# Performance work log

Hardware: AMD Instinct MI355X
Metric: run time of the kernel (lower is better)

## Reference

```python
import math
import jax
import jax.numpy as jnp
from jax import lax

D_MODEL = 1024
BATCH = 2
SEQ = 8192
DEPTH = 2

GRID_W = 64
CTX_LEN = 256
EPS = 1e-6
ROPE_BASE = 10000.0
N_MOD = 9

A_HEADS = 4
A_QK = 32
A_V = 2 * A_QK
A_QCOLS = A_HEADS * 2 * A_QK
A_COLS = 2 * A_QCOLS + A_HEADS * A_V
A_SCALE = A_QK ** -0.5
Q_BLOCK = 128

B_HEADS = 4
B_KV_HEADS = 2
B_DIM = 64
WINDOW = 128
BLOCK = 128
B_QCOLS = B_HEADS * B_DIM
B_KCOLS = B_KV_HEADS * B_DIM
B_COLS = B_QCOLS + 2 * B_KCOLS
B_SCALE = B_DIM ** -0.5

C_HEADS = 8
C_HEAD_DIM = 64
C_INNER = C_HEADS * C_HEAD_DIM
C_GROUPS = 2
C_STATE = 64
C_CONV = 5
CHUNK = 128
C_XBC = C_INNER + 2 * C_GROUPS * C_STATE
C_COLS = C_INNER + C_XBC + 2 * C_HEADS

IN_COLS = A_COLS + B_COLS + C_COLS
MIX_WIDTH = A_HEADS * A_V + B_HEADS * B_DIM + C_INNER
D_FF = 2816


def rms_norm(x, w):
    xf = x.astype(jnp.float32)
    y = xf * lax.rsqrt(jnp.mean(xf * xf, axis=-1, keepdims=True) + EPS)
    return (y * w.astype(jnp.float32)).astype(x.dtype)


def modulate(h, shift, scale):
    return h * (1 + scale) + shift


def adaln_chunks(mod):
    m = mod.reshape(-1, 1, N_MOD, D_MODEL)
    return [m[:, :, i] for i in range(N_MOD)]


def swiglu(h, w13, w2):
    g, u = jnp.split(h @ w13, 2, axis=-1)
    return (jax.nn.silu(g) * u) @ w2


def axial_rope_tables(seq_len, dim):
    rows = seq_len // GRID_W
    row = jnp.repeat(jnp.arange(rows, dtype=jnp.float32), GRID_W)
    col = jnp.tile(jnp.arange(GRID_W, dtype=jnp.float32), rows)
    quarter = dim // 4
    inv_freq = ROPE_BASE ** (-jnp.arange(quarter, dtype=jnp.float32) / quarter)
    ar = row[:, None] * inv_freq
    ac = col[:, None] * inv_freq
    ang = jnp.concatenate([ar, ar, ac, ac], axis=-1)
    return jnp.cos(ang), jnp.sin(ang)


def axial_rope(x, cos, sin):
    d = x.shape[-1]
    half, quarter = d // 2, d // 4

    def rot(u):
        return jnp.concatenate([-u[..., quarter:], u[..., :quarter]], axis=-1)

    xr = jnp.concatenate([rot(x[..., :half]), rot(x[..., half:])], axis=-1)
    shape = (1, x.shape[1]) + (1,) * (x.ndim - 3) + (d,)
    return x * cos.reshape(shape).astype(x.dtype) + xr * sin.reshape(shape).astype(x.dtype)


def diff_heads(p, qn, kn):
    b, t = p.shape[:2]
    q = rms_norm(p[..., :A_QCOLS].reshape(b, t, A_HEADS, 2, A_QK), qn)
    k = rms_norm(p[..., A_QCOLS:2 * A_QCOLS].reshape(b, t, A_HEADS, 2, A_QK), kn)
    v = p[..., 2 * A_QCOLS:].reshape(b, t, A_HEADS, A_V)
    return q, k, v


def diff_attend(q, k, v, lam, lam_init, subln):
    s = jnp.einsum('bqhcd,bkhcd->bhcqk', q, k).astype(jnp.float32) * A_SCALE
    p = jax.nn.softmax(s, axis=-1)
    a = p[:, :, 0] - lam * p[:, :, 1]
    o = jnp.einsum('bhqk,bkhd->bqhd', a.astype(v.dtype), v)
    return rms_norm(o, subln) * (1.0 - lam_init)


def diff_attend_latent(q, k_all, v_all, lam, lam_init, subln):
    b, s = q.shape[:2]
    nb = s // Q_BLOCK
    qb = jnp.moveaxis(q.reshape((b, nb, Q_BLOCK) + q.shape[2:]), 1, 0)
    ob = lax.map(lambda qi: diff_attend(qi, k_all, v_all, lam, lam_init, subln), qb)
    return jnp.moveaxis(ob, 0, 1).reshape(b, s, A_HEADS * A_V)


def gqa_heads(p, qn, kn):
    b, t = p.shape[:2]
    q = rms_norm(p[..., :B_QCOLS].reshape(b, t, B_HEADS, B_DIM), qn)
    k = rms_norm(p[..., B_QCOLS:B_QCOLS + B_KCOLS].reshape(b, t, B_KV_HEADS, B_DIM), kn)
    v = p[..., B_QCOLS + B_KCOLS:].reshape(b, t, B_KV_HEADS, B_DIM)
    return q, k, v


def window_attend_latent(q, k, v, k_ctx, v_ctx, sink):
    b, s, hq, d = q.shape
    g = hq // B_KV_HEADS
    nb = s // BLOCK
    qb = q.reshape(b, nb, BLOCK, B_KV_HEADS, g, d)
    pad = ((0, 0), (BLOCK, BLOCK), (0, 0), (0, 0))
    kp = jnp.pad(k, pad).reshape(b, nb + 2, BLOCK, B_KV_HEADS, d)
    vp = jnp.pad(v, pad).reshape(b, nb + 2, BLOCK, B_KV_HEADS, d)
    kw = jnp.concatenate([kp[:, :-2], kp[:, 1:-1], kp[:, 2:]], axis=2)
    vw = jnp.concatenate([vp[:, :-2], vp[:, 1:-1], vp[:, 2:]], axis=2)
    s_win = jnp.einsum('bnqhgd,bnkhd->bnhgqk', qb, kw).astype(jnp.float32) * B_SCALE
    qpos = jnp.arange(nb)[:, None] * BLOCK + jnp.arange(BLOCK)[None, :]
    kpos = (jnp.arange(nb)[:, None] - 1) * BLOCK + jnp.arange(3 * BLOCK)[None, :]
    valid = ((jnp.abs(kpos[:, None, :] - qpos[:, :, None]) <= WINDOW)
             & (kpos >= 0)[:, None, :] & (kpos < s)[:, None, :])
    s_win = jnp.where(valid[None, :, None, None], s_win, -jnp.inf)
    s_ctx = jnp.einsum('bnqhgd,bkhd->bnhgqk', qb, k_ctx).astype(jnp.float32) * B_SCALE
    sink_col = jnp.broadcast_to(sink.reshape(1, 1, B_KV_HEADS, g, 1, 1).astype(jnp.float32),
                                s_win.shape[:-1] + (1,))
    p = jax.nn.softmax(jnp.concatenate([s_win, s_ctx, sink_col], axis=-1), axis=-1)
    nw, nc = 3 * BLOCK, k_ctx.shape[1]
    p_win = p[..., :nw].astype(v.dtype)
    p_ctx = p[..., nw:nw + nc].astype(v.dtype)
    o = (jnp.einsum('bnhgqk,bnkhd->bnqhgd', p_win, vw)
         + jnp.einsum('bnhgqk,bkhd->bnqhgd', p_ctx, v_ctx))
    return o.reshape(b, s, hq * d)


def sink_attend_ctx(q, k, v, sink):
    b, t, hq, d = q.shape
    g = hq // B_KV_HEADS
    qg = q.reshape(b, t, B_KV_HEADS, g, d)
    s = jnp.einsum('bqhgd,bkhd->bhgqk', qg, k).astype(jnp.float32) * B_SCALE
    sink_col = jnp.broadcast_to(sink.reshape(1, B_KV_HEADS, g, 1, 1).astype(jnp.float32), s.shape[:-1] + (1,))
    p = jax.nn.softmax(jnp.concatenate([s, sink_col], axis=-1), axis=-1)[..., :-1]
    o = jnp.einsum('bhgqk,bkhd->bqhgd', p.astype(v.dtype), v)
    return o.reshape(b, t, hq * d)


def conv_centred(u, w, bias):
    ch = u.shape[-1]
    y = lax.conv_general_dilated(u, w.reshape(C_CONV, 1, ch).astype(u.dtype), window_strides=(1,),
                                 padding=[(C_CONV // 2, C_CONV // 2)],
                                 dimension_numbers=('NWC', 'WIO', 'NWC'), feature_group_count=ch)
    return jax.nn.silu(y + bias.astype(u.dtype))


def ssm_inputs(p, conv_w, conv_b):
    b, t = p.shape[:2]
    z = p[..., :C_INNER]
    xbc = conv_centred(p[..., C_INNER:C_INNER + C_XBC], conv_w, conv_b)
    xs = xbc[..., :C_INNER].reshape(b, t, C_HEADS, C_HEAD_DIM)
    bm = xbc[..., C_INNER:C_INNER + C_GROUPS * C_STATE].reshape(b, t, C_GROUPS, C_STATE)
    cm = xbc[..., C_INNER + C_GROUPS * C_STATE:].reshape(b, t, C_GROUPS, C_STATE)
    dt_raw = p[..., C_INNER + C_XBC:].reshape(b, t, 2, C_HEADS)
    return z, xs, bm, cm, dt_raw


def segsum(a):
    t = a.shape[-1]
    rep = jnp.broadcast_to(a[..., :, None], a.shape + (t,))
    cs = jnp.cumsum(jnp.where(jnp.tril(jnp.ones((t, t), bool), -1), rep, 0.0), axis=-2)
    return jnp.where(jnp.tril(jnp.ones((t, t), bool)), cs, -jnp.inf)


def ssd_scan(x, dt, A, bm, cm, init):
    b, t, h, pdim = x.shape
    g, n = bm.shape[2], bm.shape[3]
    r = h // g
    nc = t // CHUNK
    f32 = jnp.float32
    xdt = (x.astype(f32) * dt[..., None]).reshape(b, nc, CHUNK, g, r, pdim)
    a = jnp.moveaxis((dt * A).reshape(b, nc, CHUNK, g, r), 2, -1)
    a_cs = jnp.cumsum(a, axis=-1)
    bc = bm.astype(f32).reshape(b, nc, CHUNK, g, n)
    cc = cm.astype(f32).reshape(b, nc, CHUNK, g, n)
    decay_in = jnp.exp(segsum(a))
    cb = jnp.einsum('bclgn,bcsgn->bcgls', cc, bc)
    y_diag = jnp.einsum('bcgls,bcgrls,bcsgrp->bclgrp', cb, decay_in, xdt)
    decay_to_end = jnp.exp(a_cs[..., -1:] - a_cs)
    states = jnp.einsum('bclgn,bcgrl,bclgrp->bcgrpn', bc, decay_to_end, xdt)
    states = jnp.concatenate([init[:, None].astype(f32), states], axis=1)
    chunk_a = jnp.pad(jnp.moveaxis(a_cs[..., -1], 1, -1), ((0, 0), (0, 0), (0, 0), (1, 0)))
    decay_chunk = jnp.exp(segsum(chunk_a))
    new_states = jnp.einsum('bgrzc,bcgrpn->bzgrpn', decay_chunk, states)
    y_off = jnp.einsum('bclgn,bcgrpn,bcgrl->bclgrp', cc, new_states[:, :-1], jnp.exp(a_cs))
    y = (y_diag + y_off).reshape(b, t, h, pdim).astype(x.dtype)
    return y, new_states[:, -1]


def bidir_ssd(xs_c, b_c, c_c, dtr_c, xs_l, b_l, c_l, dtr_l, dt_bias, a_log):
    bsz = xs_l.shape[0]
    init = jnp.zeros((bsz, C_GROUPS, C_HEADS // C_GROUPS, C_HEAD_DIM, C_STATE), jnp.float32)
    y_ctx, y_lat = [], []
    for direction in range(2):
        if direction == 0:
            flip = lambda u: u
        else:
            flip = lambda u: jnp.flip(u, axis=1)
        A = -jnp.exp(a_log[direction].astype(jnp.float32))
        dt_c = jax.nn.softplus(dtr_c[..., direction, :].astype(jnp.float32) + dt_bias[direction].astype(jnp.float32))
        dt_l = jax.nn.softplus(dtr_l[..., direction, :].astype(jnp.float32) + dt_bias[direction].astype(jnp.float32))
        yc, h_ctx = ssd_scan(flip(xs_c), flip(dt_c), A, flip(b_c), flip(c_c), init)
        yl, _ = ssd_scan(flip(xs_l), flip(dt_l), A, flip(b_l), flip(c_l), h_ctx)
        y_ctx.append(flip(yc))
        y_lat.append(flip(yl))
    return y_ctx[0] + y_ctx[1], y_lat[0] + y_lat[1]


def ssm_output(y, xs, z, d_skip, gnorm):
    b, t = y.shape[:2]
    y = (y + d_skip[:, None].astype(y.dtype) * xs).reshape(b, t, C_INNER) * jax.nn.silu(z)
    y = rms_norm(y.reshape(b, t, C_GROUPS, C_INNER // C_GROUPS), gnorm.reshape(C_GROUPS, C_INNER // C_GROUPS))
    return y.reshape(b, t, C_INNER)


def hybrid_mixer(h_ctx, h_lat, cos_a, sin_a, cos_b, sin_b, w_in, qn_a, kn_a, lam, lam_init, subln_a,
                 qn_b, kn_b, sink_b, conv_w, conv_b, dt_bias, a_log, d_skip, gnorm_c, with_ctx_out):
# ... rest of the reference not shown
```

## Files before the change

### kernel.hip

```cpp
#include <hip/hip_runtime.h>
#include <hip/hip_cooperative_groups.h>
#include <cstdio>
namespace cg = cooperative_groups;

typedef __attribute__((ext_vector_type(8))) short bf16x8;
typedef __attribute__((ext_vector_type(4))) short s16x4;
typedef __attribute__((ext_vector_type(16))) float f32x16;
typedef __attribute__((ext_vector_type(2))) float f32x2;
typedef __attribute__((ext_vector_type(2))) __bf16 bf16x2_t;
typedef unsigned short u16;
typedef __attribute__((ext_vector_type(4))) unsigned u32x4;
#define DI __device__ __forceinline__
#define MFMA32(a, b, c) __builtin_amdgcn_mfma_f32_32x32x16_bf16((a), (b), (c), 0, 0, 0)

constexpr int TB = 8448, TR = 16896, DM = 1024, DFF = 2816, PST = 2560, NCTX = 256;
constexpr float LOG2E = 1.4426950408889634f;
constexpr float EPS = 1e-6f;

constexpr size_t al256(size_t x) { return (x + 255) & ~(size_t)255; }
constexpr size_t OFF_XC = 0;
constexpr size_t OFF_H = al256(OFF_XC + (size_t)512 * 1024 * 4);
constexpr size_t OFF_R1 = al256(OFF_H + (size_t)TR * 1024 * 2);
constexpr size_t OFF_DTRAW = al256(OFF_R1 + (size_t)TR * DFF * 2);
constexpr size_t OFF_QA = al256(OFF_DTRAW + (size_t)TR * 16 * 4);
// ... 80 lines not shown
#pragma unroll
    for (unsigned j = 0; j < 16; ++j) { const unsigned c = xb_ld(&bar[XB_XCNT(j)]); sum += c; cnt += (c > 0u) ? 1u : 0u; mine = (j == x) ? c : mine; }
    if (sum == G) break;
    __builtin_amdgcn_s_sleep(1);
    if ((++sp & 255u) == 0u) { if (xb_ld(&bar[XB_TMO])) break; if (sp > XB_SPIN_CAP) { atomicAdd(&bar[XB_TMO], 1u); break; } }
  }
  nloc = mine > 0u ? mine : 1u; nx = cnt > 0u ? cnt : 1u;
}
DI void xcd_barrier(const XcdBarrier& b) {
  asm volatile("s_waitcnt vmcnt(0)" ::: "memory");
  __syncthreads();
  if (threadIdx.x == 0) {
    unsigned* bar = b.bar;
    __builtin_amdgcn_s_waitcnt(0);
    unsigned nloc = b.st[0], nx = b.st[1];
    if (nloc == 0u) { xcd_barrier_complete(bar, b.x, nloc, nx); b.st[0] = nloc; b.st[1] = nx; }
    const unsigned old = xb_add(&bar[XB_XSUB(b.x)], 1u);
    const unsigned gen = old / nloc;
    if (old + 1u == (gen + 1u) * nloc) {
      __builtin_amdgcn_fence(__ATOMIC_RELEASE, "agent");
      asm volatile("s_waitcnt vmcnt(0)" ::: "memory");
      const unsigned og = xb_add(&bar[XB_TOP], 1u);
      const unsigned tg = og / nx;
      if (og + 1u == (tg + 1u) * nx) xb_add(&bar[XB_TOPGEN], 1u);
      else XB_SPIN(xb_ld(&bar[XB_TOPGEN]) == tg, bar);
      __builtin_amdgcn_fence(__ATOMIC_ACQUIRE, "agent");
      xb_add(&bar[XB_XGEN(b.x)], 1u);
      asm volatile("s_waitcnt vmcnt(0)" ::: "memory");
    } else {
      XB_SPIN(xb_ld(&bar[XB_XGEN(b.x)]) == gen, bar);
      __builtin_amdgcn_fence(__ATOMIC_ACQUIRE, "agent");
      asm volatile("s_waitcnt vmcnt(0)" ::: "memory");
    }
  }
  __syncthreads();
}

DI void convert_tile(const float* __restrict__ src, u16* __restrict__ dst, int K, int N, int ntn, int idx, bool swiglu_perm, char* smem) {
  float* tile = (float*)smem;
  const int t = opq(threadIdx.x);
  const int kt = idx / ntn, nt = idx % ntn, k0 = kt * 64, n0 = nt * 64;
  {
    const int col = t & 63, r0 = t >> 6;
    const int n = n0 + col;
    float vv[16];
#pragma unroll
    for (int q = 0; q < 16; ++q) vv[q] = (n < N) ? __builtin_nontemporal_load(&src[(size_t)(k0 + r0 + 4 * q) * N + n]) : 0.0f;
#pragma unroll
    for (int q = 0; q < 16; ++q) tile[col * 65 + r0 + 4 * q] = vv[q];
  }
  __syncthreads();
  {
    const int kp = t & 31, nn0 = t >> 5;
#pragma unroll
    for (int j = 0; j < 8; ++j) {
      const int nn = nn0 + 8 * j, n = n0 + nn;
      int np = n;
      if (swiglu_perm) {
        if (n < DFF) np = (n >> 5) * 64 + (n & 31);
        else { int jj = n - DFF; np = (jj >> 5) * 64 + 32 + (jj & 31); }
      }
      unsigned v = pk2(tile[nn * 65 + 2 * kp], tile[nn * 65 + 2 * kp + 1]);
      *(unsigned*)(dst + (size_t)np * K + k0 + 2 * kp) = v;
    }
  }
  __syncthreads();
}

constexpr int CV_T0 = 1408, CV_T1 = CV_T0 + 704, CV_T2 = CV_T1 + 672, CV_T3 = CV_T2 + 256, CV_T4 = CV_T3 + 1408, CV_T5 = CV_T4 + 704;

DI void convert_item(const Params& p, int l, int idx, char* smem) {
  if (idx < CV_T0) convert_tile(p.in[7] + (size_t)l * 1024 * 5632, (u16*)(p.ws + OFF_W13A), 1024, 5632, 88, idx, true, smem);
  else if (idx < CV_T1) convert_tile(p.in[8] + (size_t)l * 2816 * 1024, (u16*)(p.ws + OFF_W2A), 2816, 1024, 16, idx - CV_T0, false, smem);
  else if (idx < CV_T2) convert_tile(p.in[10] + (size_t)l * 1024 * 2576, (u16*)(p.ws + OFF_WIN), 1024, 2576, 42, idx - CV_T1, false, smem);
  else if (idx < CV_T3) convert_tile(p.in[11] + (size_t)l * 1024 * 1024, (u16*)(p.ws + OFF_WOUT), 1024, 1024, 16, idx - CV_T2, false, smem);
  else if (idx < CV_T4) convert_tile(p.in[29] + (size_t)l * 1024 * 5632, (u16*)(p.ws + OFF_W13B), 1024, 5632, 88, idx - CV_T3, true, smem);
  else convert_tile(p.in[30] + (size_t)l * 2816 * 1024, (u16*)(p.ws + OFF_W2B), 2816, 1024, 16, idx - CV_T4, false, smem);
}

DI void mods_item(const Params& p, int idx, char* smem) {
  float* sv = (float*)smem;
  float* red = sv + 3072;
  const int t = opq(threadIdx.x);
  const int l = idx / 288, n0 = (idx % 288) * 32;
  for (int e = t; e < 3072; e += 256) {
    int v = e >> 10, k = e & 1023;
    float xv = (v < 2) ? p.in[1][v * 1024 + k] : p.in[3][k];
    sv[e] = fsilu(xv);
  }
  __syncthreads();
  const int c = t & 31, kg = t >> 5;
  const float* w = p.in[4] + (size_t)l * 1024 * 9216 + n0 + c;
  float a0 = 0.f, a1 = 0.f, a2 = 0.f;
#pragma unroll 32
  for (int k = kg * 128; k < kg * 128 + 128; ++k) {
    float wv = __builtin_nontemporal_load(&w[(size_t)k * 9216]);
    a0 += sv[k] * wv; a1 += sv[1024 + k] * wv; a2 += sv[2048 + k] * wv;
  }
  red[(kg * 3 + 0) * 32 + c] = a0; red[(kg * 3 + 1) * 32 + c] = a1; red[(kg * 3 + 2) * 32 + c] = a2;
  __syncthreads();
  if (t < 96) {
    int v = t >> 5, cc = t & 31;
    float s = p.in[5][l * 9216 + n0 + cc];
#pragma unroll
    for (int g = 0; g < 8; ++g) s += red[(g * 3 + v) * 32 + cc];
    ((float*)(p.ws + OFF_MODS))[(l * 3 + v) * 9216 + n0 + cc] = s;
  }
  __syncthreads();
}

DI void misc_item(const Params& p) {
  const int t_ = opq(threadIdx.x);
  if (t_ < 2) {
    const int l = t_;
    float s1 = 0.f, s2 = 0.f, mqa = 0.f, mka = 0.f;
    for (int i = 0; i < 32; ++i) {
      s1 += p.in[14][l * 32 + i] * p.in[15][l * 32 + i];
      s2 += p.in[16][l * 32 + i] * p.in[17][l * 32 + i];
      mqa = fmaxf(mqa, fabsf(p.in[12][l * 32 + i]));
      mka = fmaxf(mka, fabsf(p.in[13][l * 32 + i]));
    }
    float mqb = 0.f, mkb = 0.f;
    for (int i = 0; i < 64; ++i) {
      mqb = fmaxf(mqb, fabsf(p.in[19][l * 64 + i]));
      mkb = fmaxf(mkb, fabsf(p.in[20][l * 64 + i]));
    }
    float lam_init = 0.8f - 0.6f * expf(-0.3f * (float)l);
    float* m = (float*)(p.ws + OFF_MISC);
    m[l * 4 + 0] = expf(s1) - expf(s2) + lam_init;
    m[l * 4 + 1] = lam_init;
    m[l * 4 + 2] = 32.0f * mqa * mka * 0.17677669529663687f * LOG2E * 1.01f;
    m[l * 4 + 3] = 64.0f * mqb * mkb * 0.125f * LOG2E * 1.01f;
  }
}

DI void normmod_phase(const Params& p, int l, int which, int bid, int nb) {
  const float* nw = p.in[which == 0 ? 6 : (which == 1 ? 9 : 28)] + l * DM;
  const int t_ = opq(threadIdx.x);
  const int wave = t_ >> 6, lane = t_ & 63;
  u16* H = (u16*)(p.ws + OFF_H);
  const bool from_input = (l == 0 && which == 0);
  for (int R = bid * 4 + wave; R < TR; R += nb * 4) {
    const int b = R / TB, i = R % TB;
    const bool isctx = i < NCTX;
    const float* src = from_input ? input_row(p, b, i) : stream_row(p, b, i);
    const float* mod = (const float*)(p.ws + OFF_MODS) + (size_t)(l * 3 + (isctx ? 2 : b)) * 9216;
    const float* shift = mod + (which * 3) * DM;
    const float* scale = mod + (which * 3 + 1) * DM;
    float4 v[4];
    float ss = 0.f;
#pragma unroll
    for (int j = 0; j < 4; ++j) {
      v[j] = ((const float4*)src)[lane + 64 * j];
      ss += v[j].x * v[j].x + v[j].y * v[j].y + v[j].z * v[j].z + v[j].w * v[j].w;
    }
    ss = wave_sum(ss);
    const float rinv = rsqrtf(ss * (1.0f / DM) + EPS);
    if (from_input) {
      float* dstrow = stream_row(p, b, i);
#pragma unroll
      for (int j = 0; j < 4; ++j) ((float4*)dstrow)[lane + 64 * j] = v[j];
    }
#pragma unroll
    for (int j = 0; j < 4; ++j) {
      const int c4 = lane + 64 * j;
      float4 w4 = ((const float4*)nw)[c4], sh = ((const float4*)shift)[c4], sc = ((const float4*)scale)[c4];
      float y0 = v[j].x * rinv * w4.x * (1.0f + sc.x) + sh.x;
      float y1 = v[j].y * rinv * w4.y * (1.0f + sc.y) + sh.y;
      float y2 = v[j].z * rinv * w4.z * (1.0f + sc.z) + sh.z;
      float y3 = v[j].w * rinv * w4.w * (1.0f + sc.w) + sh.w;
      uint2 o; o.x = pk2(y0, y1); o.y = pk2(y2, y3);
      *(uint2*)(H + (size_t)R * DM + c4 * 4) = o;
    }
  }
}

constexpr int G_LD = 40, G_STAGE = 384 * G_LD;
DI void gemm_gload(u32x4 (&ra)[4], u32x4 (&rb)[2], const u16* __restrict__ Agt, const u16* __restrict__ Bgt, int K, int kt) {
#pragma unroll
  for (int j = 0; j < 4; ++j) ra[j] = *(const u32x4*)(Agt + (size_t)(64 * j) * K + kt * 32);
#pragma unroll
  for (int j = 0; j < 2; ++j) rb[j] = *(const u32x4*)(Bgt + (size_t)(64 * j) * K + kt * 32);
}
DI void gemm_sstore(const u32x4 (&ra)[4], const u32x4 (&rb)[2], u16* sAt, u16* sBt) {
#pragma unroll
  for (int j = 0; j < 4; ++j) *(u32x4*)(sAt + 64 * j * G_LD) = ra[j];
#pragma unroll
  for (int j = 0; j < 2; ++j) *(u32x4*)(sBt + 64 * j * G_LD) = rb[j];
}
template <bool SWAP>
DI void gemm_compute(f32x16 (&acc)[4][2], const u16* a_, const u16* b_, int wm, int wn, int r, int hh) {
#pragma unroll
  for (int kk = 0; kk < 2; ++kk) {
    bf16x8 af[4], bfr[2];
#pragma unroll
    for (int mi = 0; mi < 4; ++mi) af[mi] = *(const bf16x8*)(a_ + (wm * 128 + mi * 32 + r) * G_LD + kk * 16 + hh * 8);
#pragma unroll
    for (int ni = 0; ni < 2; ++ni) bfr[ni] = *(const bf16x8*)(b_ + (wn * 64 + ni * 32 + r) * G_LD + kk * 16 + hh * 8);
#pragma unroll
    for (int mi = 0; mi < 4; ++mi)
#pragma unroll
      for (int ni = 0; ni < 2; ++ni) acc[mi][ni] = SWAP ? MFMA32(bfr[ni], af[mi], acc[mi][ni]) : MFMA32(af[mi], bfr[ni], acc[mi][ni]);
  }
  __builtin_amdgcn_iglp_opt(0);
}
template <bool SWAP>
DI void gemm_tile_kloop(f32x16 (&acc)[4][2], const u16* __restrict__ A, const u16* __restrict__ Bt, int K, int mt, int nt, int k0, int k1,
                        char* smem, int t, int wm, int wn, int r, int hh) {
#pragma unroll
  for (int a = 0; a < 4; ++a)
#pragma unroll
    for (int c = 0; c < 2; ++c)
#pragma unroll
      for (int i = 0; i < 16; ++i) acc[a][c][i] = 0.f;
  u16* sm = (u16*)smem;
  const int lrow = t >> 2, lkc = (t & 3) * 8;
  const u16* Agt = A + (size_t)(mt * 256 + lrow) * K + lkc;
  const u16* Bgt = Bt + (size_t)(nt * 128 + lrow) * K + lkc;
  u16* sAt = sm + lrow * G_LD + lkc;
  u16* sBt = sm + 256 * G_LD + lrow * G_LD + lkc;
  u32x4 ra0[4], rb0[2], ra1[4], rb1[2];
  gemm_gload(ra0, rb0, Agt, Bgt, K, k0);
  gemm_sstore(ra0, rb0, sAt, sBt);
  gemm_gload(ra1, rb1, Agt, Bgt, K, k0 + 1);
  __syncthreads();
  for (int kt = k0; kt < k1; kt += 2) {
    gemm_compute<SWAP>(acc, sm, sm + 256 * G_LD, wm, wn, r, hh);
    gemm_sstore(ra1, rb1, sAt + G_STAGE, sBt + G_STAGE);
    gemm_gload(ra0, rb0, Agt, Bgt, K, min(kt + 2, k1 - 1));
    __syncthreads();
    gemm_compute<SWAP>(acc, sm + G_STAGE, sm + G_STAGE + 256 * G_LD, wm, wn, r, hh);
    gemm_sstore(ra0, rb0, sAt, sBt);
    gemm_gload(ra1, rb1, Agt, Bgt, K, min(kt + 3, k1 - 1));
    __syncthreads();
  }
}

DI void gemm_tile_kloop_pf(f32x16 (&acc)[4][2], const u16* __restrict__ A, const u16* __restrict__ Bt, int K, int mt, int nt, int nk,
                           char* smem, int t, int wm, int wn, int r, int hh, u32x4 (&ra0)[4], u32x4 (&rb0)[2]) {
#pragma unroll
  for (int a = 0; a < 4; ++a)
#pragma unroll
    for (int c = 0; c < 2; ++c)
#pragma unroll
      for (int i = 0; i < 16; ++i) acc[a][c][i] = 0.f;
  u16* sm = (u16*)smem;
  const int lrow = t >> 2, lkc = (t & 3) * 8;
  const u16* Agt = A + (size_t)(mt * 256 + lrow) * K + lkc;
  const u16* Bgt = Bt + (size_t)(nt * 128 + lrow) * K + lkc;
  u16* sAt = sm + lrow * G_LD + lkc;
  u16* sBt = sm + 256 * G_LD + lrow * G_LD + lkc;
  u32x4 ra1[4], rb1[2];
  gemm_sstore(ra0, rb0, sAt, sBt);
  gemm_gload(ra1, rb1, Agt, Bgt, K, 1);
  __syncthreads();
  for (int kt = 0; kt < nk; kt += 2) {
    gemm_compute<false>(acc, sm, sm + 256 * G_LD, wm, wn, r, hh);
    gemm_sstore(ra1, rb1, sAt + G_STAGE, sBt + G_STAGE);
    gemm_gload(ra0, rb0, Agt, Bgt, K, min(kt + 2, nk - 1));
    __syncthreads();
    gemm_compute<false>(acc, sm + G_STAGE, sm + G_STAGE + 256 * G_LD, wm, wn, r, hh);
    gemm_sstore(ra0, rb0, sAt, sBt);
    gemm_gload(ra1, rb1, Agt, Bgt, K, min(kt + 3, nk - 1));
    __syncthreads();
  }
}

DI void st4bf_(u16* ptr, float a, float b, float c, float d) { uint2 u; u.x = pk2(a, b); u.y = pk2(c, d); *(uint2*)ptr = u; }
DI void epi_win(const Params& p, int l, f32x16 (&acc)[4][2], int mt, int nt, int wm, int wn, int r_, int hh_) {
  const int r = opq(r_), hh = opq(hh_);
  const int b = (mt * 256) / TB, i0 = (mt * 256) % TB;
  const bool isctx = i0 < NCTX;
#pragma unroll
  for (int mi = 0; mi < 4; ++mi) {
    const int itok = i0 + wm * 128 + mi * 32 + r;
    const size_t R = (size_t)b * TB + itok;
    const int tpos = itok - NCTX;
    const float rowp = (float)(tpos >> 6), colp = (float)(tpos & 63);
    if (nt < 4) {
      const bool isq = nt < 2;
      const float* w = p.in[isq ? 12 : 13] + l * 32;
      u16* dst = (u16*)(p.ws + (isq ? OFF_QA : OFF_KA)) + R * 256 + (nt & 1) * 128 + wn * 64;
      const float osc = isq ? 0.17677669529663687f * LOG2E : 1.0f;
#pragma unroll
      for (int ni = 0; ni < 2; ++ni) {
        f32x16& v = acc[mi][ni];
        float ss = 0.f;
#pragma unroll
        for (int i = 0; i < 16; ++i) ss += v[i] * v[i];
        ss += __shfl_xor(ss, 32);
        const float rinv = rsqrtf(ss * (1.0f / 32) + EPS);
#pragma unroll
        for (int i = 0; i < 16; ++i) v[i] *= rinv * w[crow(i, hh)];
        if (!isctx) {
#pragma unroll
          for (int g2 = 0; g2 < 2; ++g2)
#pragma unroll
            for (int e = 0; e < 4; ++e) {
              const int i = 8 * g2 + e;
              const float idx = (float)(e + 4 * hh);
              const float ang = (g2 == 0 ? rowp : colp) * __builtin_amdgcn_exp2f(-idx * (13.287712379549449f / 8));
              const float c = __cosf(ang), s = __sinf(ang);
              const float a = v[i], bb = v[i + 4];
              v[i] = a * c - bb * s;
              v[i + 4] = bb * c + a * s;
            }
        }
#pragma unroll
        for (int g = 0; g < 4; ++g) st4bf_(dst + ni * 32 + 8 * g + 4 * hh, v[4 * g] * osc, v[4 * g + 1] * osc, v[4 * g + 2] * osc, v[4 * g + 3] * osc);
      }
    } else if (nt < 6) {
      u16* VAT = (u16*)(p.ws + OFF_VAT);
#pragma unroll
      for (int ni = 0; ni < 2; ++ni)
#pragma unroll
        for (int i = 0; i < 16; ++i) {
          const int ch = (nt - 4) * 128 + wn * 64 + ni * 32 + crow(i, hh);
          VAT[((size_t)b * 256 + ch) * TB + itok] = f2bf(acc[mi][ni][i]);
        }
    } else if (nt < 9) {
      const bool isq = nt < 8;
      const float* w = p.in[isq ? 19 : 20] + l * 64;
      u16* dst = isq ? (u16*)(p.ws + OFF_QB) + R * 256 + ((nt - 6) * 2 + wn) * 64 : (u16*)(p.ws + OFF_KB) + R * 128 + wn * 64;
      const float osc = isq ? 0.125f * LOG2E : 1.0f;
      f32x16 (&v)[2] = acc[mi];
      float ss = 0.f;
#pragma unroll
      for (int ni = 0; ni < 2; ++ni)
#pragma unroll
        for (int i = 0; i < 16; ++i) ss += v[ni][i] * v[ni][i];
      ss += __shfl_xor(ss, 32);
      const float rinv = rsqrtf(ss * (1.0f / 64) + EPS);
#pragma unroll
      for (int ni = 0; ni < 2; ++ni)
#pragma unroll
        for (int i = 0; i < 16; ++i) v[ni][i] *= rinv * w[ni * 32 + crow(i, hh)];
      if (!isctx) {
#pragma unroll
        for (int ni = 0; ni < 2; ++ni)
#pragma unroll
          for (int i = 0; i < 8; ++i) {
            const float idx = (float)crow(i, hh);
            const float ang = (ni == 0 ? rowp : colp) * __builtin_amdgcn_exp2f(-idx * (13.287712379549449f / 16));
            const float c = __cosf(ang), s = __sinf(ang);
            const float a = v[ni][i], bb = v[ni][i + 8];
            v[ni][i] = a * c - bb * s;
            v[ni][i + 8] = bb * c + a * s;
          }
      }
#pragma unroll
      for (int ni = 0; ni < 2; ++ni)
#pragma unroll
        for (int g = 0; g < 4; ++g)
          st4bf_(dst + ni * 32 + 8 * g + 4 * hh, v[ni][4 * g] * osc, v[ni][4 * g + 1] * osc, v[ni][4 * g + 2] * osc, v[ni][4 * g + 3] * osc);
    } else if (nt == 9) {
      u16* VBT = (u16*)(p.ws + OFF_VBT);
#pragma unroll
      for (int ni = 0; ni < 2; ++ni)
#pragma unroll
        for (int i = 0; i < 16; ++i) {
          const int ch = wn * 64 + ni * 32 + crow(i, hh);
          VBT[((size_t)b * 128 + ch) * TB + itok] = f2bf(acc[mi][ni][i]);
        }
    } else if (nt < 20) {
      u16* dst = (nt < 14) ? (u16*)(p.ws + OFF_Z) + R * 512 + (nt - 10) * 128 + wn * 64
                           : (u16*)(p.ws + OFF_R1) + R * 768 + (nt - 14) * 128 + wn * 64;
#pragma unroll
      for (int ni = 0; ni < 2; ++ni)
#pragma unroll
        for (int g = 0; g < 4; ++g)
          st4bf_(dst + ni * 32 + 8 * g + 4 * hh, acc[mi][ni][4 * g], acc[mi][ni][4 * g + 1], acc[mi][ni][4 * g + 2], acc[mi][ni][4 * g + 3]);
    } else {
      if (wn == 0) {
        float* DT = (float*)(p.ws + OFF_DT);
#pragma unroll
        for (int i = 0; i < 8; ++i) {
          const int c = crow(i, hh);
          const float x = acc[mi][0][i] + p.in[24][l * 16 + c];
          const float y = fexp(x);
          DT[R * 16 + c] = (x > 15.f) ? x : ((y < 1e-3f) ? (y - 0.5f * y * y) : logf(1.0f + y));
        }
      }
    }
    __builtin_amdgcn_sched_barrier(0);
  }
}

template <int EPI>
DI void gemm_phase(const Params& p, int l, const u16* __restrict__ A, int K, const u16* __restrict__ Bt, int ntn,
                   float coef, int gate_chunk, char* smem, int bid, int nb) {
  const int t = opq(threadIdx.x), lane = t & 63, wave = t >> 6, wm = wave >> 1, wn = wave & 1, r = lane & 31, hh = lane >> 5;
  const int ntiles = 66 * ntn;
  const int nk = K / 32;
  const int xcd = bid & 7, jloc = bid >> 3, chunk = nb >> 3;
  f32x16 acc[4][2];
  if (EPI == 1) {
    const int nk2 = nk >> 1;
    const long U = (long)ntiles * nk2;
    const int ord = xcd * chunk + jloc;
    long u = U * ord / nb;
    const long u_end = U * (ord + 1) / nb;
    while (u < u_end) {
      const int tile = (int)(u / nk2), kk0 = (int)(u % nk2);
      const int cnt = (int)min((long)(nk2 - kk0), u_end - u);
      const int mt = tile / ntn, nt = tile % ntn;
      gemm_tile_kloop<false>(acc, A, Bt, K, mt, nt, kk0 * 2, (kk0 + cnt) * 2, smem, t, wm, wn, r, hh);
      const int b = (mt * 256) / TB, i0 = (mt * 256) % TB;
      const bool isctx = i0 < NCTX;
      const float* gate = (const float*)(p.ws + OFF_MODS) + (size_t)(l * 3 + (isctx ? 2 : b)) * 9216 + gate_chunk * DM;
      float* tbase = stream_row(p, b, i0);
      const int re = opq(r), he = opq(hh);
#pragma unroll
      for (int ni = 0; ni < 2; ++ni) {
        const int col = nt * 128 + wn * 64 + ni * 32 + re;
        const float gc = coef * gate[col];
        const unsigned voff = (unsigned)((wm * 128 + 4 * he) * DM + col);
#pragma unroll
        for (int mi = 0; mi < 4; ++mi)
#pragma unroll
          for (int i = 0; i < 16; ++i)
            unsafeAtomicAdd(tbase + (voff + (unsigned)((mi * 32 + (i & 3) + 8 * (i >> 2)) * DM)), gc * acc[mi][ni][i]);
      }
      u += cnt;
    }
    return;
  }
  if (EPI == 0) {
    const int lrow = t >> 2, lkc = (t & 3) * 8;
    u32x4 pa[4], pb[2];
    int cidx = xcd, mt = 0, nt = 0;
    bool have = (cidx * chunk < ntiles) && (cidx * chunk + jloc < ntiles);
    if (have) {
      const int o = cidx * chunk + jloc;
      if (o < 64 * ntn) { const int grp = o / (8 * ntn), within = o % (8 * ntn); nt = within >> 3; mt = grp * 8 + (within & 7); }
      else { const int within = o - 64 * ntn; nt = within >> 1; mt = 64 + (within & 1); }
      gemm_gload(pa, pb, A + (size_t)(mt * 256 + lrow) * K + lkc, Bt + (size_t)(nt * 128 + lrow) * K + lkc, K, 0);
    }
    while (have) {
      gemm_tile_kloop_pf(acc, A, Bt, K, mt, nt, nk, smem, t, wm, wn, r, hh, pa, pb);
      const int cmt = mt, cnt_ = nt;
      cidx += 8;
      have = (cidx * chunk < ntiles) && (cidx * chunk + jloc < ntiles);
      if (have) {
        const int o = cidx * chunk + jloc;
        if (o < 64 * ntn) { const int grp = o / (8 * ntn), within = o % (8 * ntn); nt = within >> 3; mt = grp * 8 + (within & 7); }
        else { const int within = o - 64 * ntn; nt = within >> 1; mt = 64 + (within & 1); }
        gemm_gload(pa, pb, A + (size_t)(mt * 256 + lrow) * K + lkc, Bt + (size_t)(nt * 128 + lrow) * K + lkc, K, 0);
      }
      u16* tbase = (u16*)(p.ws + OFF_R1) + (size_t)(cmt * 256) * DFF;
      const int re = opq(r), he = opq(hh);
      const unsigned voff = (unsigned)((wm * 128 + 4 * he) * DFF + (cnt_ * 128 + wn * 64) / 2 + re);
#pragma unroll
      for (int mi = 0; mi < 4; ++mi)
#pragma unroll
        for (int i = 0; i < 16; ++i) {
          const float g = acc[mi][0][i], u = acc[mi][1][i];
          tbase[voff + (unsigned)((mi * 32 + (i & 3) + 8 * (i >> 2)) * DFF)] = f2bf(fsilu(g) * u);
        }
    }
    return;
  }
  for (int cidx = xcd; cidx * chunk < ntiles; cidx += 8) {
    const int o = cidx * chunk + jloc;
    if (o >= ntiles) break;
    int mt, nt;
    if (o < 64 * ntn) { const int grp = o / (8 * ntn), within = o % (8 * ntn); nt = within >> 3; mt = grp * 8 + (within & 7); }
    else { const int within = o - 64 * ntn; nt = within >> 1; mt = 64 + (within & 1); }
    gemm_tile_kloop<EPI == 2>(acc, A, Bt, K, mt, nt, 0, nk, smem, t, wm, wn, r, hh);
    const int row_base = mt * 256 + wm * 128;
    if (EPI == 0) {
      u16* tbase = (u16*)(p.ws + OFF_R1) + (size_t)(mt * 256) * DFF;
      const int re = opq(r), he = opq(hh);
      const unsigned voff = (unsigned)((wm * 128 + 4 * he) * DFF + (nt * 128 + wn * 64) / 2 + re);
#pragma unroll
      for (int mi = 0; mi < 4; ++mi)
#pragma unroll
        for (int i = 0; i < 16; ++i) {
          const float g = acc[mi][0][i], u = acc[mi][1][i];
          tbase[voff + (unsigned)((mi * 32 + (i & 3) + 8 * (i >> 2)) * DFF)] = f2bf(fsilu(g) * u);
        }
    } else {
      epi_win(p, l, acc, mt, nt, wm, wn, r, hh);
    }
  }
}

DI void cv4bf(uint2 u, float (&v)[4]) { v[0] = bflo(u.x); v[1] = bfhi(u.x); v[2] = bflo(u.y); v[3] = bfhi(u.y); }
DI void ld4bf(const u16* ptr, float (&v)[4]) { cv4bf(*(const uint2*)ptr, v); }
DI void st4bf(u16* ptr, const float (&v)[4]) {
  uint2 u; u.x = pk2(v[0], v[1]); u.y = pk2(v[2], v[3]);
  *(uint2*)ptr = u;
}
DI void postproc_phase(const Params& p, int l, int bid, int nb) {
  const int t_ = opq(threadIdx.x);
  const int wave = t_ >> 6, lane = t_ & 63;
  const u16* XR = (const u16*)(p.ws + OFF_R1);
  u16* XS = (u16*)(p.ws + OFF_XS); u16* BM = (u16*)(p.ws + OFF_BM); u16* CM = (u16*)(p.ws + OFF_CM);
  const float* conv_w = p.in[22] + (size_t)l * 5 * 768; const float* conv_b = p.in[23] + l * 768;
  float4 cw[3][5], cb[3];
#pragma unroll
  for (int pass = 0; pass < 3; ++pass) {
    cb[pass] = *(const float4*)(conv_b + pass * 256 + lane * 4);
#pragma unroll
    for (int j = 0; j < 5; ++j) cw[pass][j] = *(const float4*)(conv_w + j * 768 + pass * 256 + lane * 4);
  }
  for (int R = bid * 4 + wave; R < TR; R += nb * 4) {
    const int b = R / TB, i = R % TB;
    const bool isctx = i < NCTX;
    uint2 ucv[3][5];
#pragma unroll
    for (int j = 0; j < 5; ++j) {
      const int ii = i + j - 2;
      const bool valid = isctx ? (ii >= 0 && ii < NCTX) : (ii >= NCTX && ii < TB);
      const u16* src = XR + (size_t)(b * TB + (valid ? ii : i)) * 768 + lane * 4;
#pragma unroll
      for (int pass = 0; pass < 3; ++pass) {
        uint2 u = *(const uint2*)(src + pass * 256);
        if (!valid) { u.x = 0u; u.y = 0u; }
        ucv[pass][j] = u;
      }
    }
#pragma unroll
    for (int pass = 0; pass < 3; ++pass) {
      float acc[4] = {cb[pass].x, cb[pass].y, cb[pass].z, cb[pass].w};
#pragma unroll
      for (int j = 0; j < 5; ++j) {
        float xv[4];
        cv4bf(ucv[pass][j], xv);
        acc[0] += xv[0] * cw[pass][j].x; acc[1] += xv[1] * cw[pass][j].y; acc[2] += xv[2] * cw[pass][j].z; acc[3] += xv[3] * cw[pass][j].w;
      }
#pragma unroll
      for (int e = 0; e < 4; ++e) acc[e] = fsilu(acc[e]);
      if (pass < 2) st4bf(XS + (size_t)R * 512 + pass * 256 + lane * 4, acc);
      else if (lane < 32) st4bf(BM + (size_t)R * 128 + lane * 4, acc);
      else st4bf(CM + (size_t)R * 128 + (lane - 32) * 4, acc);
    }
  }
}

template <int DQK, bool MASK>
DI void attn_stream(const bf16x8* bq, const u16* __restrict__ Kp, int ldk, const u16* __restrict__ VTp, int ldvt, int kt0, int kt1,
                    int qpos, float m2, f32x16* O, float& lsum, int lane) {
  const int r = lane & 31, hh = lane >> 5;
#pragma unroll 2
// ... 399 lines not shown
    for (int st = 0; st < 4; ++st) {
      f32x16 cbt;
#pragma unroll
      for (int k = 0; k < 16; ++k) cbt[k] = 0.f;
#pragma unroll
      for (int ks = 0; ks < 4; ++ks) {
        bf16x8 bfrag = *(const bf16x8*)(sB + (st * 32 + r) * 72 + ks * 16 + hh * 8);
        cbt = MFMA32(bfrag, cf[ks], cbt);
      }
#pragma unroll
      for (int dir = 0; dir < 2; ++dir) {
        const float* cumv = s_cum + (hl * 2 + dir) * 128;
        const float* dtv = s_dt + (hl * 2 + dir) * 128;
        const float cl = cumv[ltok];
        float m[16];
#pragma unroll
        for (int k = 0; k < 16; ++k) {
          const int s = st * 32 + crow(k, hh);
          const bool valid = (dir == 0) ? (s <= ltok) : (s >= ltok);
          float val = valid ? cbt[k] * fexp(cl - cumv[s]) * dtv[s] : 0.f;
          if (dir == 0 && s == ltok) val += dskip;
          m[k] = val;
        }
#pragma unroll
        for (int s2 = 0; s2 < 2; ++s2) {
          bf16x8 pf = pack8(m + 8 * s2);
#pragma unroll
          for (int pt = 0; pt < 2; ++pt) {
            const u16* xp = myXT + (pt * 32 + r) * 136 + st * 32 + 16 * s2 + 4 * hh;
            s16x4 lo = *(const s16x4*)xp;
            s16x4 hi = *(const s16x4*)(xp + 8);
            bf16x8 xf = __builtin_shufflevector(lo, hi, 0, 1, 2, 3, 4, 5, 6, 7);
            Y[pt] = MFMA32(xf, pf, Y[pt]);
          }
        }
      }
    }
#pragma unroll
    for (int pt = 0; pt < 2; ++pt)
#pragma unroll
      for (int gq = 0; gq < 4; ++gq) {
        const int ch0 = h * 64 + pt * 32 + 8 * gq + 4 * hh;
        float zv[4];
        ld4bf(Z + R * 512 + ch0, zv);
        float yv[4];
#pragma unroll
        for (int e = 0; e < 4; ++e) { yv[e] = Y[pt][4 * gq + e] * fsilu(zv[e]); ssq += yv[e] * yv[e]; }
        st4bf(MIX + R * DM + 512 + ch0, yv);
      }
  }
  ssq += __shfl_xor(ssq, 32);
  if (hh == 0) s_red[wave * 32 + r] = ssq;
  __syncthreads();
  ssq += s_red[(wave ^ 2) * 32 + r];
  const float rinv = rsqrtf(ssq * (1.0f / 256) + EPS);
  const float* gn = p.in[27] + l * 512;
  for (int hl2 = 0; hl2 < 2; ++hl2) {
    const int h = g * 4 + hpair * 2 + hl2;
#pragma unroll
    for (int pt = 0; pt < 2; ++pt)
#pragma unroll
      for (int gq = 0; gq < 4; ++gq) {
        const int ch0 = h * 64 + pt * 32 + 8 * gq + 4 * hh;
        float yv[4];
        ld4bf(MIX + R * DM + 512 + ch0, yv);
#pragma unroll
        for (int e = 0; e < 4; ++e) yv[e] = yv[e] * rinv * gn[ch0 + e];
        st4bf(MIX + R * DM + 512 + ch0, yv);
      }
  }
}

__global__ void __launch_bounds__(256, 2) fwd_megakernel(Params p) {
  __shared__ __attribute__((aligned(16))) char smem[73728];
  __shared__ uint4 xb_words;
  cg::grid_group grid = cg::this_grid();
  const int bid = blockIdx.x, nb = gridDim.x;
  unsigned* bar = (unsigned*)(p.ws + OFF_BAR);
  if (threadIdx.x == 0) xb_words = make_uint4(0u, 0u, 0u, 0u);
  __syncthreads();
  const XcdBarrier xb = xcd_barrier_post(bar, (volatile LAS unsigned*)&xb_words);
  if (p.ws == nullptr) grid.sync();

  for (int it = bid; it < CV_T5 + 576 + 1; it += nb) {
    if (it < CV_T5) convert_item(p, 0, it, smem);
    else if (it < CV_T5 + 576) mods_item(p, it - CV_T5, smem);
    else misc_item(p);
  }
  xcd_barrier(xb);

  for (int l = 0; l < 2; ++l) {
    const bool last = (l == 1);
    if (l == 1) {
      for (int it = bid; it < CV_T5; it += nb) convert_item(p, 1, it, smem);
    }
    normmod_phase(p, l, 0, bid, nb);
    xcd_barrier(xb);
    gemm_phase<0>(p, l, (const u16*)(p.ws + OFF_H), 1024, (const u16*)(p.ws + OFF_W13A), 44, 0.f, 0, smem, bid, nb);
    xcd_barrier(xb);
    gemm_phase<1>(p, l, (const u16*)(p.ws + OFF_R1), 2816, (const u16*)(p.ws + OFF_W2A), 8, 0.5f, 2, smem, bid, nb);
    xcd_barrier(xb);
    normmod_phase(p, l, 1, bid, nb);
    xcd_barrier(xb);
    gemm_phase<2>(p, l, (const u16*)(p.ws + OFF_H), 1024, (const u16*)(p.ws + OFF_WIN), 21, 0.f, 0, smem, bid, nb);
    xcd_barrier(xb);
    postproc_phase(p, l, bid, nb);
    xcd_barrier(xb);
    {
      const int nA = 512, nB = 512, nS = 1056, nAc = last ? 0 : 16, nBc = last ? 0 : 16;
      const int tot = nA + nB + nS + nAc + nBc;
      for (int it0 = bid; it0 < tot; it0 += nb) {
        int j = it0;
        if (j < nA + nB) j = (j & ~511) | ((j & 7) << 6) | ((j >> 3) & 63);
        if (j < nA) { attnA_item(p, l, j >> 8, (j >> 6) & 3, NCTX + (j & 63) * 128, TB, smem); continue; }
        j -= nA;
        if (j < nB) { attnB_item(p, l, j >> 8, (j >> 6) & 3, j & 63, false); continue; }
        j -= nB;
        if (j < nS) { ssd1_item(p, l, j / 528, (j % 528) >> 3, j & 7, smem); continue; }
        j -= nS;
        if (j < nAc) { attnA_item(p, l, j >> 3, (j >> 1) & 3, (j & 1) * 128, NCTX, smem); continue; }
        j -= nAc;
        attnB_item(p, l, j >> 3, (j >> 1) & 3, j & 1, true);
      }
    }
    xcd_barrier(xb);
    ssd2_phase(p, bid, nb);
    xcd_barrier(xb);
    {
      const int skip = last ? 8 : 0;
      for (int it = bid; it < 2 * (264 - skip); it += nb) {
        const int b = it / (264 - skip), rem = it % (264 - skip) + skip, mc = rem >> 2, g = (rem >> 1) & 1, th = rem & 1;
        ssd3_item(p, l, b, mc, g, th, smem);
      }
    }
    xcd_barrier(xb);
    gemm_phase<1>(p, l, (const u16*)(p.ws + OFF_H), 1024, (const u16*)(p.ws + OFF_WOUT), 8, 1.0f, 5, smem, bid, nb);
    xcd_barrier(xb);
    normmod_phase(p, l, 2, bid, nb);
    xcd_barrier(xb);
    gemm_phase<0>(p, l, (const u16*)(p.ws + OFF_H), 1024, (const u16*)(p.ws + OFF_W13B), 44, 0.f, 0, smem, bid, nb);
    xcd_barrier(xb);
    gemm_phase<1>(p, l, (const u16*)(p.ws + OFF_R1), 2816, (const u16*)(p.ws + OFF_W2B), 8, 0.5f, 8, smem, bid, nb);
    if (!last) xcd_barrier(xb);
  }
}

extern "C" void kernel_launch(void* const* d_in, const int* in_sizes, int n_in, void* d_out, int out_size,
                              void* d_ws, size_t ws_size, hipStream_t stream) {
  static int grid_blocks = 0;
  if (!grid_blocks) {
    int dev = 0, cus = 0, per_cu = 0;
    (void)hipGetDevice(&dev);
    (void)hipDeviceGetAttribute(&cus, hipDeviceAttributeMultiprocessorCount, dev);
    (void)hipOccupancyMaxActiveBlocksPerMultiprocessor(&per_cu, fwd_megakernel, 256, 0);
    if (per_cu > 2) per_cu = 2;
    if (per_cu < 1) per_cu = 1;
    grid_blocks = cus * per_cu;
  }
  if (ws_size < WS_TOTAL) { fprintf(stderr, "workspace too small: %zu < %zu\n", ws_size, (size_t)WS_TOTAL); return; }
  Params p{};
  for (int i = 0; i < 31; ++i) p.in[i] = (const float*)d_in[i];
  p.out = (float*)d_out;
  p.ws = (char*)d_ws;
  (void)hipMemsetAsync((char*)d_ws + OFF_BAR, 0, XCD_BAR_WORDS * sizeof(unsigned), stream);
  void* args[] = {&p};
  hipError_t e = hipLaunchCooperativeKernel((void*)fwd_megakernel, dim3(grid_blocks), dim3(256), args, 0, stream);
  if (e != hipSuccess) fprintf(stderr, "cooperative launch failed: %s (grid %d)\n", hipGetErrorString(e), grid_blocks);
}
```

Baseline: 3.435 ms.

## Split modulation GEMV into finer items and drop cross-tile prefetch SwiGLU GEMM path

The adaLN modulation GEMV now uses 16-column items with 16 k-groups of 64 rows instead of 32-column items with 8 k-groups of 128, doubling the work-item count to spread the weight streaming over more blocks in the prologue. Separately, the specialized EPI==0 path that prefetched the next tile's first K slice across tile boundaries is removed, so the SwiGLU up-projection falls back to the generic tile loop. The first change trades fewer rows per thread for more items and reduction overhead. The second loses the cross-tile load overlap but simplifies the code and may lower register pressure.

Measured after the change: 3.403 ms. Within noise of the previous version (-0.9%).

```diff
diff --git a/kernel.hip b/kernel.hip
--- a/kernel.hip
+++ b/kernel.hip
@@ -186,28 +186,28 @@
   float* sv = (float*)smem;
   float* red = sv + 3072;
   const int t = opq(threadIdx.x);
-  const int l = idx / 288, n0 = (idx % 288) * 32;
+  const int l = idx / 576, n0 = (idx % 576) * 16;
   for (int e = t; e < 3072; e += 256) {
     int v = e >> 10, k = e & 1023;
     float xv = (v < 2) ? p.in[1][v * 1024 + k] : p.in[3][k];
     sv[e] = fsilu(xv);
   }
   __syncthreads();
-  const int c = t & 31, kg = t >> 5;
+  const int c = t & 15, kg = t >> 4;
   const float* w = p.in[4] + (size_t)l * 1024 * 9216 + n0 + c;
   float a0 = 0.f, a1 = 0.f, a2 = 0.f;
 #pragma unroll 32
-  for (int k = kg * 128; k < kg * 128 + 128; ++k) {
+  for (int k = kg * 64; k < kg * 64 + 64; ++k) {
     float wv = __builtin_nontemporal_load(&w[(size_t)k * 9216]);
     a0 += sv[k] * wv; a1 += sv[1024 + k] * wv; a2 += sv[2048 + k] * wv;
   }
-  red[(kg * 3 + 0) * 32 + c] = a0; red[(kg * 3 + 1) * 32 + c] = a1; red[(kg * 3 + 2) * 32 + c] = a2;
-  __syncthreads();
-  if (t < 96) {
-    int v = t >> 5, cc = t & 31;
+  red[(kg * 3 + 0) * 16 + c] = a0; red[(kg * 3 + 1) * 16 + c] = a1; red[(kg * 3 + 2) * 16 + c] = a2;
+  __syncthreads();
+  if (t < 48) {
+    int v = t >> 4, cc = t & 15;
     float s = p.in[5][l * 9216 + n0 + cc];
 #pragma unroll
-    for (int g = 0; g < 8; ++g) s += red[(g * 3 + v) * 32 + cc];
+    for (int g = 0; g < 16; ++g) s += red[(g * 3 + v) * 16 + cc];
     ((float*)(p.ws + OFF_MODS))[(l * 3 + v) * 9216 + n0 + cc] = s;
   }
   __syncthreads();
@@ -336,36 +336,6 @@
     gemm_compute<SWAP>(acc, sm + G_STAGE, sm + G_STAGE + 256 * G_LD, wm, wn, r, hh);
     gemm_sstore(ra0, rb0, sAt, sBt);
     gemm_gload(ra1, rb1, Agt, Bgt, K, min(kt + 3, k1 - 1));
-    __syncthreads();
-  }
-}
-
-DI void gemm_tile_kloop_pf(f32x16 (&acc)[4][2], const u16* __restrict__ A, const u16* __restrict__ Bt, int K, int mt, int nt, int nk,
-                           char* smem, int t, int wm, int wn, int r, int hh, u32x4 (&ra0)[4], u32x4 (&rb0)[2]) {
-#pragma unroll
-  for (int a = 0; a < 4; ++a)
-#pragma unroll
-    for (int c = 0; c < 2; ++c)
-#pragma unroll
-      for (int i = 0; i < 16; ++i) acc[a][c][i] = 0.f;
-  u16* sm = (u16*)smem;
-  const int lrow = t >> 2, lkc = (t & 3) * 8;
-  const u16* Agt = A + (size_t)(mt * 256 + lrow) * K + lkc;
-  const u16* Bgt = Bt + (size_t)(nt * 128 + lrow) * K + lkc;
-  u16* sAt = sm + lrow * G_LD + lkc;
-  u16* sBt = sm + 256 * G_LD + lrow * G_LD + lkc;
-  u32x4 ra1[4], rb1[2];
-  gemm_sstore(ra0, rb0, sAt, sBt);
-  gemm_gload(ra1, rb1, Agt, Bgt, K, 1);
-  __syncthreads();
-  for (int kt = 0; kt < nk; kt += 2) {
-    gemm_compute<false>(acc, sm, sm + 256 * G_LD, wm, wn, r, hh);
-    gemm_sstore(ra1, rb1, sAt + G_STAGE, sBt + G_STAGE);
-    gemm_gload(ra0, rb0, Agt, Bgt, K, min(kt + 2, nk - 1));
-    __syncthreads();
-    gemm_compute<false>(acc, sm + G_STAGE, sm + G_STAGE + 256 * G_LD, wm, wn, r, hh);
-    gemm_sstore(ra0, rb0, sAt, sBt);
-    gemm_gload(ra1, rb1, Agt, Bgt, K, min(kt + 3, nk - 1));
     __syncthreads();
   }
 }
@@ -529,41 +499,6 @@
     }
     return;
   }
-  if (EPI == 0) {
-    const int lrow = t >> 2, lkc = (t & 3) * 8;
-    u32x4 pa[4], pb[2];
-    int cidx = xcd, mt = 0, nt = 0;
-    bool have = (cidx * chunk < ntiles) && (cidx * chunk + jloc < ntiles);
-    if (have) {
-      const int o = cidx * chunk + jloc;
-      if (o < 64 * ntn) { const int grp = o / (8 * ntn), within = o % (8 * ntn); nt = within >> 3; mt = grp * 8 + (within & 7); }
-      else { const int within = o - 64 * ntn; nt = within >> 1; mt = 64 + (within & 1); }
-      gemm_gload(pa, pb, A + (size_t)(mt * 256 + lrow) * K + lkc, Bt + (size_t)(nt * 128 + lrow) * K + lkc, K, 0);
-    }
-    while (have) {
-      gemm_tile_kloop_pf(acc, A, Bt, K, mt, nt, nk, smem, t, wm, wn, r, hh, pa, pb);
-      const int cmt = mt, cnt_ = nt;
-      cidx += 8;
-      have = (cidx * chunk < ntiles) && (cidx * chunk + jloc < ntiles);
-      if (have) {
-        const int o = cidx * chunk + jloc;
-        if (o < 64 * ntn) { const int grp = o / (8 * ntn), within = o % (8 * ntn); nt = within >> 3; mt = grp * 8 + (within & 7); }
-        else { const int within = o - 64 * ntn; nt = within >> 1; mt = 64 + (within & 1); }
-        gemm_gload(pa, pb, A + (size_t)(mt * 256 + lrow) * K + lkc, Bt + (size_t)(nt * 128 + lrow) * K + lkc, K, 0);
-      }
-      u16* tbase = (u16*)(p.ws + OFF_R1) + (size_t)(cmt * 256) * DFF;
-      const int re = opq(r), he = opq(hh);
-      const unsigned voff = (unsigned)((wm * 128 + 4 * he) * DFF + (cnt_ * 128 + wn * 64) / 2 + re);
-#pragma unroll
-      for (int mi = 0; mi < 4; ++mi)
-#pragma unroll
-        for (int i = 0; i < 16; ++i) {
-          const float g = acc[mi][0][i], u = acc[mi][1][i];
-          tbase[voff + (unsigned)((mi * 32 + (i & 3) + 8 * (i >> 2)) * DFF)] = f2bf(fsilu(g) * u);
-        }
-    }
-    return;
-  }
   for (int cidx = xcd; cidx * chunk < ntiles; cidx += 8) {
     const int o = cidx * chunk + jloc;
     if (o >= ntiles) break;
@@ -1129,9 +1064,9 @@
   const XcdBarrier xb = xcd_barrier_post(bar, (volatile LAS unsigned*)&xb_words);
   if (p.ws == nullptr) grid.sync();
 
-  for (int it = bid; it < CV_T5 + 576 + 1; it += nb) {
+  for (int it = bid; it < CV_T5 + 1152 + 1; it += nb) {
     if (it < CV_T5) convert_item(p, 0, it, smem);
-    else if (it < CV_T5 + 576) mods_item(p, it - CV_T5, smem);
+    else if (it < CV_T5 + 1152) mods_item(p, it - CV_T5, smem);
     else misc_item(p);
   }
   xcd_barrier(xb);
```
